# Kernel tuning notes

Measured on AMD Instinct MI355X. Metric: run time of the kernel, lower is better.

Reference implementation:

```python
import jax
import jax.numpy as jnp
from jax import lax

D_MODEL = 1024
BATCH = 4
SEQ = 4096
DEPTH = 2
DEC_BATCH = 32
DEC_SEQ = 8
PAST_LEN = 8192
PAGE_SIZE = 128

HEAD_DIM = 64
A_HEADS = D_MODEL // (2 * HEAD_DIM)
DIL_PAIRS = ((128, 1), (512, 4), (2048, 16))
DIL_MAX = 2048
RNN_WIDTH = D_MODEL // 2
RNN_BLOCKS = RNN_WIDTH // HEAD_DIM
CONV_W = 4
LRU_C = 8.0
C_HEADS = D_MODEL // HEAD_DIM
C_KV_HEADS = C_HEADS // 4
CMP_LEN = 32
CMP_STRIDE = 16
SEL_BLOCK = 64
SEL_TOP = 16
WIN = 512
FFN_HIDDEN = -(-8 * D_MODEL // (3 * 256)) * 256
N_EVEN = (DEPTH + 1) // 2
N_ODD = DEPTH // 2
A_WIDTH = A_HEADS * HEAD_DIM
AB_IN = 3 * A_WIDTH + 2 * RNN_WIDTH
AB_MIX = A_WIDTH + RNN_WIDTH
C_Q = C_HEADS * HEAD_DIM
C_KV = 2 * C_KV_HEADS * HEAD_DIM
C_IN = C_Q + 3 * C_KV + 3 * C_HEADS
DIL_Q_BLOCK = 128
SEL_Q_BLOCK = 64
WIN_Q_BLOCK = 128
NEG = -1e30
FORCE_BONUS = 1e3
EPS = 1e-6


def _rms_norm(x, g):
    xf = x.astype(jnp.float32)
    y = xf * lax.rsqrt(jnp.mean(xf * xf, axis=-1, keepdims=True) + EPS) * g.astype(jnp.float32)
    return y.astype(x.dtype)


def _alibi_slopes(n):
    return 2.0 ** (-8.0 * jnp.arange(1, n + 1, dtype=jnp.float32) / n)


def _masked_softmax(s, mask):
    s = jnp.where(mask, s, NEG)
    m = jnp.max(s, axis=-1, keepdims=True)
    p = jnp.where(mask, jnp.exp(s - m), 0.0)
    return p / jnp.maximum(jnp.sum(p, axis=-1, keepdims=True), 1e-30)


def _blocked_map(fn, q, pos, block):
    b, t = q.shape[0], q.shape[1]
    if t <= block or t % block:
        return fn((q, pos))
    nb = t // block
    qb = jnp.moveaxis(q.reshape((b, nb, block) + q.shape[2:]), 1, 0)
    out = lax.map(fn, (qb, pos.reshape(nb, block)))

    def unblock(o):
        o = jnp.moveaxis(o, 0, 1)
        return o.reshape((b, t) + o.shape[3:])
    return jax.tree_util.tree_map(unblock, out)


def _gather_pages(pool, page_table):
    rows = pool[page_table]
    return rows.reshape((page_table.shape[0], -1) + pool.shape[2:])


def _dilated_attention(q, kv_ctx, q_off):
    slopes = _alibi_slopes(A_HEADS)
    scale = HEAD_DIM ** -0.5

    def block_fn(args):
        qb, qc = args
        lses, outs = [], []
        for window, dil in DIL_PAIRS:
            dist = jnp.arange(window // dil + 1) * dil
            idx = qc[:, None] - dist[None, :]
            kvg = jnp.take(kv_ctx, jnp.maximum(idx, 0), axis=1)
            s = jnp.einsum('bthd,btkhd->bhtk', qb, kvg[:, :, :, 0], preferred_element_type=jnp.float32) * scale
            s = s - slopes[:, None, None] * dist.astype(jnp.float32)
            s = jnp.where(idx >= 0, s, NEG)
            m = jnp.max(s, axis=-1, keepdims=True)
            p = jnp.exp(s - m)
            l = jnp.sum(p, axis=-1, keepdims=True)
            outs.append(jnp.einsum('bhtk,btkhd->bthd', p / l, kvg[:, :, :, 1].astype(jnp.float32)))
            lses.append(jnp.swapaxes((m + jnp.log(l))[..., 0], 1, 2))
        wts = jax.nn.softmax(jnp.stack(lses), axis=0)[..., None]
        return jnp.sum(wts * jnp.stack(outs), axis=0).astype(qb.dtype)

    pos = q_off + jnp.arange(q.shape[1])
    return _blocked_map(block_fn, q, pos, DIL_Q_BLOCK)


def _rg_lru(xr, gate, conv_prev, h_prev, conv_w, conv_b, gate_a_w, gate_a_b, gate_x_w, gate_x_b, lru_lambda):
    b, t, _ = xr.shape
    xin = jnp.concatenate([conv_prev.astype(xr.dtype), xr], axis=1)
    xc = conv_b + sum(xin[:, k:k + t] * conv_w[k] for k in range(CONV_W))
    xb = xc.reshape(b, t, RNN_BLOCKS, RNN_WIDTH // RNN_BLOCKS)
    rg = jax.nn.sigmoid((jnp.einsum('btni,nij->btnj', xb, gate_a_w).reshape(b, t, RNN_WIDTH) + gate_a_b).astype(jnp.float32))
    ig = jax.nn.sigmoid((jnp.einsum('btni,nij->btnj', xb, gate_x_w).reshape(b, t, RNN_WIDTH) + gate_x_b).astype(jnp.float32))
    log_a = -LRU_C * rg * jax.nn.softplus(-lru_lambda.astype(jnp.float32))
    a = jnp.exp(log_a)
    u = jnp.sqrt(-jnp.expm1(2.0 * log_a)) * ig * xc.astype(jnp.float32)

    def step(hc, au):
        hc = au[0] * hc + au[1]
        return hc, hc
    h_last, hs = lax.scan(step, h_prev.astype(jnp.float32), (jnp.swapaxes(a, 0, 1), jnp.swapaxes(u, 0, 1)))
    y = jnp.swapaxes(hs, 0, 1) * jax.nn.gelu(gate.astype(jnp.float32))
    return y.astype(xr.dtype), xin[:, t:], h_last.astype(h_prev.dtype)


def _mixer_ab(h, w_in, w_out, conv_w, conv_b, gate_a_w, gate_a_b, gate_x_w, gate_x_b, lru_lambda, kv_buf, conv_prev, h_prev):
    b, t, _ = h.shape
    proj = h @ w_in
    q = proj[..., :A_WIDTH].reshape(b, t, A_HEADS, HEAD_DIM)
    kv = proj[..., A_WIDTH:3 * A_WIDTH].reshape(b, t, 2, A_HEADS, HEAD_DIM)
    xr = proj[..., 3 * A_WIDTH:3 * A_WIDTH + RNN_WIDTH]
    gate = proj[..., 3 * A_WIDTH + RNN_WIDTH:]
    if kv_buf is None:
        ctx, keep = kv, min(DIL_MAX, t)
    else:
        ctx, keep = jnp.concatenate([kv_buf.astype(kv.dtype), kv], axis=1), kv_buf.shape[1]
    o_att = _dilated_attention(q, ctx, ctx.shape[1] - t)
    o_rnn, new_conv, new_h = _rg_lru(xr, gate, conv_prev, h_prev, conv_w, conv_b, gate_a_w, gate_a_b, gate_x_w, gate_x_b, lru_lambda)
    y = jnp.concatenate([o_att.reshape(b, t, A_WIDTH), o_rnn], axis=-1) @ w_out
    return y, ctx[:, ctx.shape[1] - keep:], new_conv, new_h


def _compress(ctx, w_cmp, pe_cmp):
    b, tc = ctx.shape[:2]
    n_r = CMP_LEN // CMP_STRIDE
    n_ch = tc // CMP_STRIDE
    n_c = n_ch - n_r + 1
    chunks = ctx[:, :n_ch * CMP_STRIDE].reshape((b, n_ch, CMP_STRIDE) + ctx.shape[2:])
    w = w_cmp.reshape(n_r, CMP_STRIDE, 2, HEAD_DIM, HEAD_DIM)
    out = jnp.einsum('lcd,lcde->ce', pe_cmp, w_cmp)[None, None, :, None, :]
    for i in range(n_r):
        out = out + jnp.einsum('bnscgd,scde->bncge', chunks[:, i:i + n_c], w[i])
    end = jnp.arange(n_c) * CMP_STRIDE + CMP_LEN - 1
    return out.astype(ctx.dtype), end


def _cmp_to_sel(n_c, n_sel):
    cs = jnp.arange(n_c)[:, None] * CMP_STRIDE
    ss = jnp.arange(n_sel)[None, :] * SEL_BLOCK
    ov = jnp.minimum(cs + CMP_LEN, ss + SEL_BLOCK) - jnp.maximum(cs, ss)
    return jnp.maximum(ov, 0).astype(jnp.float32) / CMP_STRIDE


def _band_attention(q, kv_ctx, q_off, slopes):
    scale = HEAD_DIM ** -0.5
    kv_pad = jnp.pad(kv_ctx, ((0, 0), (WIN, 0), (0, 0), (0, 0), (0, 0)))

    def block_fn(args):
        qb, qc = args
        tb = qb.shape[1]
        kvb = lax.dynamic_slice_in_dim(kv_pad, qc[0], tb + WIN, axis=1)
        kc = qc[0] - WIN + jnp.arange(tb + WIN)
        dist = qc[:, None] - kc[None, :]
        ok = (dist >= 0) & (dist <= WIN) & (kc >= 0)[None, :]
        s = jnp.einsum('btgrd,bsgd->bgrts', qb, kvb[:, :, 0], preferred_element_type=jnp.float32) * scale
        s = s - slopes[:, :, None, None] * dist.astype(jnp.float32)
        p = _masked_softmax(s, ok)
        return jnp.einsum('bgrts,bsgd->btgrd', p, kvb[:, :, 1])

    pos = q_off + jnp.arange(q.shape[1])
    return _blocked_map(block_fn, q, pos, WIN_Q_BLOCK)


def _mixer_nsa(h, w_in, w_out, w_cmp, pe_cmp, past_cmp, past_sel, win_buf):
    b, t, _ = h.shape
    g, r = C_KV_HEADS, C_HEADS // C_KV_HEADS
    scale = HEAD_DIM ** -0.5
    slopes = _alibi_slopes(C_HEADS).reshape(g, r)
    proj = h @ w_in
    q = proj[..., :C_Q].reshape(b, t, g, r, HEAD_DIM)
    kv_cmp, kv_sel, kv_win = [proj[..., C_Q + i * C_KV:C_Q + (i + 1) * C_KV].reshape(b, t, 2, g, HEAD_DIM) for i in range(3)]
    gates = jax.nn.sigmoid(proj[..., C_Q + 3 * C_KV:].astype(jnp.float32)).reshape(b, t, g, r, 3)
    if past_cmp is None:
        ctx_cmp, ctx_sel = kv_cmp, kv_sel
    else:
        ctx_cmp = jnp.concatenate([past_cmp.astype(kv_cmp.dtype), kv_cmp], axis=1)
        ctx_sel = jnp.concatenate([past_sel.astype(kv_sel.dtype), kv_sel], axis=1)
    if win_buf is None:
        ctx_win, keep = kv_win, min(WIN, t)
    else:
        ctx_win, keep = jnp.concatenate([win_buf.astype(kv_win.dtype), kv_win], axis=1), win_buf.shape[1]
    tc = ctx_cmp.shape[1]
    pos = (tc - t) + jnp.arange(t)
    kvc, cmp_end = _compress(ctx_cmp, w_cmp, pe_cmp)
    kc, vc = kvc[:, :, 0], kvc[:, :, 1]
    n_c = kvc.shape[1]
    n_sel = -(-tc // SEL_BLOCK)
    n_top = min(SEL_TOP, n_sel)
    sel_blocks = jnp.pad(ctx_sel, ((0, 0), (0, n_sel * SEL_BLOCK - tc), (0, 0), (0, 0), (0, 0)))
    sel_blocks = sel_blocks.reshape(b, n_sel, SEL_BLOCK, 2, g, HEAD_DIM).transpose(0, 4, 1, 2, 3, 5)
    cmp2sel = _cmp_to_sel(n_c, n_sel)
    bi = jnp.arange(b)[:, None, None, None]
    gi = jnp.arange(g)[None, :, None, None]
    blk = jnp.arange(n_sel)
    tok_off = jnp.arange(SEL_BLOCK)

    def block_fn(args):
        qb, qp = args
        tb = qb.shape[1]
        s = jnp.einsum('btgrd,bngd->bgrtn', qb, kc, preferred_element_type=jnp.float32) * scale
        s = s - slopes[:, :, None, None] * (qp[:, None] - cmp_end[None, :]).astype(jnp.float32)
        p = _masked_softmax(s, cmp_end[None, :] <= qp[:, None])
        o_cmp = jnp.einsum('bgrtn,bngd->btgrd', p, vc)
        imp = jnp.einsum('bgrtn,nj->bgtj', p, cmp2sel)
        cb = qp // SEL_BLOCK
        blk_ok = blk[None, :] <= cb[:, None]
        forced = (blk[None, :] == 0) | (blk[None, :] == cb[:, None]) | (blk[None, :] == cb[:, None] - 1)
        score = jnp.where(blk_ok, imp + FORCE_BONUS * forced.astype(jnp.float32), NEG)
        top_s, top_i = lax.top_k(score, n_top)
        kvs = sel_blocks[bi, gi, top_i]
        tok = top_i[..., None] * SEL_BLOCK + tok_off
        ok = (top_s > 0.5 * NEG)[..., None] & (tok <= qp[None, None, :, None, None])
        ks = kvs[..., 0, :].reshape(b, g, tb, n_top * SEL_BLOCK, HEAD_DIM)
        vs = kvs[..., 1, :].reshape(b, g, tb, n_top * SEL_BLOCK, HEAD_DIM)
        dist = (qp[None, None, :, None, None] - tok).reshape(b, g, tb, n_top * SEL_BLOCK)
        s2 = jnp.einsum('btgrd,bgtkd->bgrtk', qb, ks, preferred_element_type=jnp.float32) * scale
        s2 = s2 - slopes[None, :, :, None, None] * dist[:, :, None].astype(jnp.float32)
        p2 = _masked_softmax(s2, ok.reshape(b, g, tb, n_top * SEL_BLOCK)[:, :, None])
# ... rest of the reference not shown
```

## Files before the change

### kernel.hip

```cpp
#include <hip/hip_runtime.h>
#include <cstdio>
#include <cstdint>
#include <type_traits>

#define LAS __attribute__((address_space(3)))
#define GAS __attribute__((address_space(1)))
typedef unsigned short bf16_t;
typedef short bf16x8 __attribute__((ext_vector_type(8)));
typedef short s16x4 __attribute__((ext_vector_type(4)));
typedef float f32x2 __attribute__((ext_vector_type(2)));
typedef float f32x4 __attribute__((ext_vector_type(4)));
typedef float f32x16 __attribute__((ext_vector_type(16)));
typedef unsigned u32x2 __attribute__((ext_vector_type(2)));
typedef unsigned u32x4 __attribute__((ext_vector_type(4)));
typedef __bf16 bf16x2_t __attribute__((ext_vector_type(2)));

constexpr int D = 1024, BP = 4, SEQ = 4096, MP = BP * SEQ, BS = 32, TS = 8, MS = BS * TS, M = MP + MS;
constexpr int PAST = 8192, PAGE = 128, NPG = PAST / PAGE;
constexpr int AB_IN = 2560, C_IN = 2608, C_IN_PAD = 2816, FF = 2816, FF2 = 2 * FF;
constexpr int DIL_KEEP = 2048, WIN = 512;
constexpr int NCP = 255, NCS = 511;
constexpr float EPS = 1e-6f;
constexpr float LOG2E = 1.4426950408889634f;
constexpr float C_SCALE2 = 0.125f * LOG2E;
// ... 462 lines not shown
#undef OROW
        }
    }
}
constexpr int NDC = BS * 255, NWC = BS * 32;
__device__ __forceinline__ void copy_item(const Frame& F, int ci) {
    const float* src; float* dst; const int lane = F.lane; bool half2 = true;
    if (ci < NDC) { const int b = ci / 255, ch = ci % 255; src = (const float*)F.a->in[2] + ((size_t)b * 2048 + 8) * 1024 + (size_t)ch * 8192; dst = F.out + O_DILS + (size_t)b * 2048 * 1024 + (size_t)ch * 8192; }
    else { const int c2 = ci - NDC, b = c2 >> 5, ch = c2 & 31; src = (const float*)F.a->in[5] + ((size_t)b * 512 + 8) * 512 + (size_t)ch * 8192; dst = F.out + O_WINS + (size_t)b * 512 * 512 + (size_t)ch * 8192; half2 = ch < 31; }
    f32x4 v[32];
#pragma unroll
    for (int j = 0; j < 16; ++j) v[j] = __builtin_nontemporal_load((const f32x4*)src + j * 64 + lane);
    if (half2) {
#pragma unroll
        for (int j = 16; j < 32; ++j) v[j] = __builtin_nontemporal_load((const f32x4*)src + j * 64 + lane); }
#pragma unroll
    for (int j = 0; j < 16; ++j) __builtin_nontemporal_store(v[j], (f32x4*)dst + j * 64 + lane);
    if (half2) {
#pragma unroll
        for (int j = 16; j < 32; ++j) __builtin_nontemporal_store(v[j], (f32x4*)dst + j * 64 + lane); }
}

namespace pg8 {
struct GatedOrder : StaticOrder {
    unsigned* flag; unsigned need; unsigned* bar;
    __device__ __forceinline__ void a_ready(const Unit& u) const {
        if (u.pm == MP / BM) {
            XB_SPIN(xb_ld(flag) < need, bar);
            __builtin_amdgcn_fence(__ATOMIC_ACQUIRE, "agent");
            asm volatile("s_waitcnt vmcnt(0)" ::: "memory");
        }
    }
};
__device__ __forceinline__ float row_rstd(const float* ssp, int row) {
    const f32x4* p = (const f32x4*)(ssp + (size_t)row * 16);
    const f32x4 a = p[0], b = p[1], c = p[2], d = p[3];
    const float s = ((a.x + a.y) + (a.z + a.w)) + ((b.x + b.y) + (b.z + b.w)) + ((c.x + c.y) + (c.z + c.w)) + ((d.x + d.y) + (d.z + d.w));
    return __builtin_amdgcn_rsqf(s * (1.f / D) + EPS);
}
__device__ __forceinline__ void unpack8(const bf16x8& v, f32x4& a, f32x4& b) {
    const u32x4 w = __builtin_bit_cast(u32x4, v);
    a = (f32x4){__uint_as_float(w.x << 16), __uint_as_float(w.x & 0xffff0000u), __uint_as_float(w.y << 16), __uint_as_float(w.y & 0xffff0000u)};
    b = (f32x4){__uint_as_float(w.z << 16), __uint_as_float(w.z & 0xffff0000u), __uint_as_float(w.w << 16), __uint_as_float(w.w & 0xffff0000u)};
}
template <bool RES_BF16, bool OUT_F32 = false>
struct EpiRes {
    static constexpr bool PERM = true, AFTER_DRAIN = false;
    const float* resF; bf16_t* Yb; float* Yf; float* ssp;
    __device__ __forceinline__ void operator()(const Acc& acc, const Unit& u, int wr, int wc, int fr, int fq) const {
        const int cb = u.pn * BM + wc * 32 + 8 * fq;
#pragma unroll
        for (int ai = 0; ai < 2; ++ai)
#pragma unroll
            for (int m = 0; m < 4; ++m) {
                const int row = u.pm * BM + ai * HALF + wr * 64 + m * 16 + fr;
                float ss = 0.f;
#pragma unroll
                for (int bj = 0; bj < 2; ++bj) {
                    const int col = cb + bj * HALF;
                    f32x4 r0, r1;
                    if (RES_BF16) unpack8(*(const bf16x8*)(Yb + (size_t)row * D + col), r0, r1);
                    else { r0 = *(const f32x4*)(resF + (size_t)row * D + col); r1 = *(const f32x4*)(resF + (size_t)row * D + col + 4); }
                    const f32x4 y0 = acc[ai][bj][m][0] + r0, y1 = acc[ai][bj][m][1] + r1;
                    if (OUT_F32) { float* yp = Yf + (size_t)row * D + col; *(f32x4*)yp = y0; *(f32x4*)(yp + 4) = y1; }
                    else *(bf16x8*)(Yb + (size_t)row * D + col) = pack8(y0, y1);
                    ss += (y0.x * y0.x + y0.y * y0.y) + (y0.z * y0.z + y0.w * y0.w) + (y1.x * y1.x + y1.y * y1.y) + (y1.z * y1.z + y1.w * y1.w);
// ... 49 lines not shown
        for (int bj = 0; bj < 2; ++bj) { g[bj][0] = *(const f32x4*)(gain + cb + bj * HALF); g[bj][1] = *(const f32x4*)(gain + cb + bj * HALF + 4); }
#pragma unroll
        for (int ai = 0; ai < 2; ++ai)
#pragma unroll
            for (int m = 0; m < 4; ++m) { const int rl = ai * HALF + wr * 64 + m * 16 + fr; const float rs = S[rl]; float* op = out + (size_t)(u.pm * BM + rl) * D + cb;
#pragma unroll
                for (int bj = 0; bj < 2; ++bj) { *(f32x4*)(op + bj * HALF) = acc[ai][bj][m][0] * rs * g[bj][0]; *(f32x4*)(op + bj * HALF + 4) = acc[ai][bj][m][1] * rs * g[bj][1]; } }
        asm volatile("s_waitcnt lgkmcnt(0)" ::: "memory"); __builtin_amdgcn_s_barrier(); asm volatile("" ::: "memory");
    }
};
struct EpiSlab {
    static constexpr bool PERM = true, AFTER_DRAIN = false;
    float* slab;
    __device__ __forceinline__ void operator()(const Acc& acc, const Unit& u, int wr, int wc, int fr, int fq) const {
        const int cb = u.pn * BM + wc * 32 + 8 * fq;
#pragma unroll
        for (int ai = 0; ai < 2; ++ai)
#pragma unroll
            for (int m = 0; m < 4; ++m) { float* rp = slab + (size_t)(ai * HALF + wr * 64 + m * 16 + fr) * D;
#pragma unroll
                for (int bj = 0; bj < 2; ++bj) { *(f32x4*)(rp + cb + bj * HALF) = acc[ai][bj][m][0]; *(f32x4*)(rp + cb + bj * HALF + 4) = acc[ai][bj][m][1]; } }
    }
};
struct EpiUp {
    static constexpr bool PERM = true, AFTER_DRAIN = false;
    const float* ssp; bf16_t* H;
    __device__ __forceinline__ void operator()(const Acc& acc, const Unit& u, int wr, int wc, int fr, int fq) const {
        const int col = u.pn * HALF + wc * 32 + 8 * fq;
#pragma unroll
        for (int ai = 0; ai < 2; ++ai)
#pragma unroll
            for (int m = 0; m < 4; ++m) {
                const int row = u.pm * BM + ai * HALF + wr * 64 + m * 16 + fr;
                const float rs = row_rstd(ssp, row);
                f32x4 h[2];
#pragma unroll
                for (int n = 0; n < 2; ++n) {
                    const f32x4 a = acc[ai][0][m][n] * rs, b = acc[ai][1][m][n] * rs;
#pragma unroll
                    for (int e = 0; e < 4; ++e) h[n][e] = a[e] * b[e] * __builtin_amdgcn_rcpf(1.f + __expf(-a[e]));
                }
                *(bf16x8*)(H + (size_t)row * FF + col) = pack8(h[0], h[1]);
            }
    }
};
struct EpiIn1 {
    static constexpr bool PERM = true, AFTER_DRAIN = false;
    const float* ssp; bf16_t* Q1; bf16_t* KVSEL; bf16_t* KVWIN; float* G1; float* out;
    __device__ __forceinline__ void operator()(const Acc& acc, const Unit& u, int wr, int wc, int fr, int fq) const {
        const int pn = u.pn;
#pragma unroll
        for (int ai = 0; ai < 2; ++ai)
#pragma unroll
            for (int m = 0; m < 4; ++m) {
                const int row = u.pm * BM + ai * HALF + wr * 64 + m * 16 + fr;
                const float rs = row_rstd(ssp, row);
                const bool smp = row >= MP; const int b = smp ? (row - MP) >> 3 : row >> 12, t = smp ? (row - MP) & 7 : row & 4095;
#pragma unroll
                for (int bj = 0; bj < 2; ++bj) {
                    const int lc = bj * HALF + wc * 32 + 8 * fq;
                    const f32x4 v0 = acc[ai][bj][m][0] * rs, v1 = acc[ai][bj][m][1] * rs;
                    if (pn < 4) { *(bf16x8*)(Q1 + (size_t)row * D + pn * 256 + lc) = pack8(v0 * C_SCALE2, v1 * C_SCALE2); }
                    else if (pn < 6) { const int col = (pn - 4) * 256 + lc;
                        float* o = smp ? out + O_CMPS + (size_t)(row - MP) * 512 + col : out + O_CMPP + (size_t)row * 512 + col;
                        *(f32x4*)o = v0; *(f32x4*)(o + 4) = v1; }
                    else if (pn < 8) { const int col = (pn - 6) * 256 + lc;
                        float* o = smp ? out + O_SELS + (size_t)(row - MP) * 512 + col : out + O_SELP + (size_t)row * 512 + col;
                        *(f32x4*)o = v0; *(f32x4*)(o + 4) = v1;
                        if (!smp) *(bf16x8*)(KVSEL + (size_t)row * 512 + col) = pack8(v0, v1); }
                    else if (pn < 10) { const int col = (pn - 8) * 256 + lc;
                        if (!smp) *(bf16x8*)(KVWIN + (size_t)row * 512 + col) = pack8(v0, v1);
                        float* o = nullptr;
                        if (smp) o = out + O_WINS + (size_t)(b * 512 + 504 + t) * 512 + col;
                        else if (t >= SEQ - WIN) o = out + O_WINP + (size_t)(b * 512 + t - (SEQ - WIN)) * 512 + col;
                        if (o) { *(f32x4*)o = v0; *(f32x4*)(o + 4) = v1; } }
                    else { if (lc < 48) { f32x4 s0, s1;
#pragma unroll
                            for (int e = 0; e < 4; ++e) { s0[e] = __builtin_amdgcn_rcpf(1.f + __expf(-v0[e])); s1[e] = __builtin_amdgcn_rcpf(1.f + __expf(-v1[e])); }
                            float* o = G1 + (size_t)row * 48 + lc; *(f32x4*)o = s0; *(f32x4*)(o + 4) = s1; } }
                }
            }
    }
};
}

template <typename T> struct Src;
template <> struct Src<bf16_t> { typedef bf16x8 raw;
    static __device__ __forceinline__ raw ld(const bf16_t* p) { return *(const bf16x8*)p; }
    static __device__ __forceinline__ bf16x8 cv(const raw& r) { return r; } };
// ... 94 lines not shown
#pragma unroll
                for (int r = 0; r < 16; ++r) s[r] -= sh;
                if (MODE == 0) {
#pragma unroll
                    for (int r = 0; r < 16; ++r) { A.o0[r] *= alpha; A.o1[r] *= alpha; } }
            }
            float ps = 0.f;
#pragma unroll
            for (int r = 0; r < 16; ++r) { s[r] = __builtin_amdgcn_exp2f(s[r]); ps += s[r]; }
            A.l += swap32_sum(ps);
        }
        if (MODE != 1) {
            const bf16x8 pf0 = pack_p(s, 0), pf1 = pack_p(s, 8);
            pv_tile(A.o0, A.o1, vf, pf0, pf1);
        }
        asm volatile("" ::: "memory");
    };
    raw_t krA[4], vrA[4];
    int t = t_end - 1;
    loads(krA, vrA, t);
    if (PFD == 2) {
        raw_t krB[4], vrB[4];
        if (t - 1 >= t_begin) loads(krB, vrB, t - 1);
        while (t >= t_begin) {
            tile(t, krA, vrA, t - 2);
            if (t - 1 < t_begin) break;
            tile(t - 1, krB, vrB, t - 3);
            t -= 2;
        }
    } else {
        for (; t >= t_begin; --t) tile(t, krA, vrA, t - 1);
    }
}
template <int KS, bool CHECK>
__device__ __forceinline__ void bias_mask(f32x16& s, float dq, float nslope2, float lo, float hi_, int hi, float base = 0.f) {
    const float dq2 = dq - (float)(KS * 4 * hi);
#pragma unroll
    for (int r = 0; r < 16; ++r) {
        const float d = dq2 - (float)(KS * ((r & 3) + 8 * (r >> 2)));
        float x = __builtin_fmaf(d, nslope2, s[r] + base);
        asm volatile("" : "+v"(x));
        if (CHECK) { const bool ok = (d >= lo) & (d <= hi_); s[r] = ok ? x : NEG_INF; } else s[r] = x;
    }
}

__device__ __forceinline__ void store_o(bf16_t* orow, const f32x16& o0, const f32x16& o1, float sc, int hi) {
#pragma unroll
    for (int i = 0; i < 4; ++i) {
        u32x2 w; w.x = cvtpk(o0[4 * i] * sc, o0[4 * i + 1] * sc); w.y = cvtpk(o0[4 * i + 2] * sc, o0[4 * i + 3] * sc); *(u32x2*)(orow + 8 * i + 4 * hi) = w;
        u32x2 x; x.x = cvtpk(o1[4 * i] * sc, o1[4 * i + 1] * sc); x.y = cvtpk(o1[4 * i + 2] * sc, o1[4 * i + 3] * sc); *(u32x2*)(orow + 32 + 8 * i + 4 * hi) = x;
    }
}

__device__ __forceinline__ void dil_item_prompt(const Frame& F, int item) {
    const int lane = F.lane, r32 = lane & 31, hi = lane >> 5;
    const int j = item & 7, blk = (item >> 3) & 15, h = (item >> 7) & 7, b = item >> 10;
    const int q0 = blk * 256 + j, q = q0 + 8 * r32;
    const bf16_t* QD = (const bf16_t*)(F.ws + WS_QD); const bf16_t* KVD = (const bf16_t*)(F.ws + WS_KVD);
    const size_t rb = (size_t)b * SEQ;
    bf16x8 qf[4];
#pragma unroll
    for (int d0 = 0; d0 < 4; ++d0) qf[d0] = *(const bf16x8*)(QD + (rb + q) * 512 + h * 64 + 16 * d0 + 8 * hi);
    const float nslope2 = -__builtin_amdgcn_exp2f(-(float)(h + 1)) * LOG2E; const bool par = (r32 & 1) != 0;
    const bf16_t* Kb = KVD + rb * 1024 + h * 64;
    AttnAcc A; acc_init(A);
    LAS unsigned char* vt = F.wscr;
#define DIL_BRANCH(ST, K0, NT, WINDOW, PAR) do { \
        const int need_ = -(K0) - 31 - q0 / (ST); const int tb_ = need_ <= 0 ? 0 : (need_ + 31) >> 5; \
        auto rp = [&](int t, int key) -> const bf16_t* { int pos = q0 + (ST) * ((K0) + 32 * t + key); pos = pos < 0 ? 0 : (pos > SEQ - 1 ? SEQ - 1 : pos); return Kb + (size_t)pos * 1024; }; \
        auto mk = [&](int t, f32x16& s, float sh) { \
            const int tb = q0 + (ST) * ((K0) + 32 * t);                      \
            const float dq = (float)(q - tb); const float lim = fminf((float)(WINDOW), (float)q); \
            bias_mask<(ST), true>(s, dq, nslope2, 0.f, lim, hi, sh); \
            if (PAR) { _Pragma("unroll") for (int r = 0; r < 16; ++r) { const bool keep = (r & 1) ? par : !par; s[r] = keep ? s[r] : NEG_INF; } } }; \
        attn_run<bf16_t, 0, 512, 2>(A, qf, tb_, (NT), vt, lane, rp, mk); } while (0)
// ... 80 lines not shown
            const int a = 4 * mt + a4, ch = ch0 + 8 * a, rb = a4 * 4;
            const f32x4 vba = *(const f32x4*)(ba + ch), vbx = *(const f32x4*)(bx + ch), vc8 = *(const f32x4*)(c8 + ch);
            f32x4 av, uv;
#pragma unroll
            for (int e = 0; e < 4; ++e) {
                const float rg = __builtin_amdgcn_rcpf(1.f + __expf(-(ga[rb + e] + vba[e])));
                const float ig = __builtin_amdgcn_rcpf(1.f + __expf(-(gx[rb + e] + vbx[e])));
                const float la = -rg * vc8[e];
                av[e] = __expf(la);
                uv[e] = __builtin_amdgcn_sqrtf(fmaxf(1.f - av[e] * av[e], 0.f)) * ig * xc[a][e];
            }
            if (valid) { *(f32x4*)(AU + ch) = av; *(f32x4*)(AU + 512 + ch) = uv; }
            if (!SAMPLE) {
#pragma unroll
                for (int sft = 1; sft < 32; sft <<= 1) {
                    const bool upper = (r32 & sft) != 0;
#pragma unroll
                    for (int e = 0; e < 4; ++e) {
                        const float pa = __shfl_xor(av[e], sft), pu = __shfl_xor(uv[e], sft);
                        const float nu = upper ? av[e] * pu + uv[e] : pa * uv[e] + pu;
                        av[e] = av[e] * pa; uv[e] = nu;
                    }
                }
                if (r32 == 0) { float* ag = (float*)(F.ws + WS_AGG) + (size_t)tile * 1024; *(f32x4*)(ag + ch) = av; *(f32x4*)(ag + 512 + ch) = uv; }
            }
            __builtin_amdgcn_sched_barrier(0);
        }
    }
}
__device__ __forceinline__ float gelu_tanh(float x) { const float z = 0.7978845608028654f * (x + 0.044715f * x * x * x); const float e = __expf(2.f * z); return 0.5f * x * (2.f - 2.f * __builtin_amdgcn_rcpf(e + 1.f)); }
template <bool SAMPLE>
__device__ __forceinline__ void rglru_scan_item(const Frame& F, int item) {
    const int lane = F.lane, n = item & 7, tile = item >> 3;
    const int b = SAMPLE ? tile : tile >> 7, tt = SAMPLE ? 0 : tile & 127;
    const int ch = 64 * n + lane;
    constexpr int NT = SAMPLE ? 8 : 32;
    const size_t row0 = SAMPLE ? (size_t)MP + b * 8 : (size_t)b * SEQ + tt * 32;
    const float* AU = (const float*)(F.ws + WS_AU) + row0 * 1024 + ch; const bf16_t* GT = (const bf16_t*)(F.ws + WS_GT) + row0 * 512 + ch;
    bf16_t* O = (bf16_t*)(F.ws + WS_O) + row0 * D + 512 + ch;
    float av[NT], uv[NT], gv[NT];
#pragma unroll
    for (int i = 0; i < NT; ++i) { av[i] = AU[(size_t)i * 1024]; uv[i] = AU[(size_t)i * 1024 + 512]; gv[i] = bf2f(GT[(size_t)i * 512]); }
    float h;
    if (SAMPLE) h = ((const float*)F.a->in[4])[b * 512 + ch];
    else { h = 0.f; const float* ag = (const float*)(F.ws + WS_AGG) + (size_t)(b * 128) * 1024 + ch;
        int c = 0;
        for (; c + 32 <= tt; c += 32) { float pa[32], ph[32];
#pragma unroll
            for (int k = 0; k < 32; ++k) { pa[k] = ag[(size_t)(c + k) * 1024]; ph[k] = ag[(size_t)(c + k) * 1024 + 512]; }
#pragma unroll
            for (int k = 0; k < 32; ++k) h = pa[k] * h + ph[k]; }
        if (c < tt) { float pa[32], ph[32];
#pragma unroll
            for (int k = 0; k < 32; ++k) { const int cc = c + k < tt ? c + k : 0; pa[k] = ag[(size_t)cc * 1024]; ph[k] = ag[(size_t)cc * 1024 + 512]; }
#pragma unroll
            for (int k = 0; k < 32; ++k) { const bool on = c + k < tt; h = on ? pa[k] * h + ph[k] : h; } }
    }
    float y[NT];
#pragma unroll
    for (int i = 0; i < NT; ++i) { h = av[i] * h + uv[i]; y[i] = h * gelu_tanh(gv[i]); }
#pragma unroll
    for (int i = 0; i < NT; ++i) O[(size_t)i * D] = (bf16_t)(cvtpk(y[i], 0.f) & 0xffffu);
    if (SAMPLE) F.out[O_RNNS + b * 512 + ch] = h;
    else if (tt == 127) F.out[O_RNNP + b * 512 + ch] = h;
}

template <bool SAMPLE, bool SPLIT = false>
__device__ __forceinline__ void compress_item(const Frame& F, int item) {
    const int lane = F.lane, r32 = lane & 31, hi = lane >> 5;
    constexpr int NTL = SAMPLE ? 64 : 32, NC = SAMPLE ? NCS : NCP;
    const int c = item & 1, nt = (item >> 1) % NTL, b = (item >> 1) / NTL;
    const int lg = lane >> 4, lch = lane & 15;
    const int* pt = (const int*)F.a->in[8] + b * NPG;
    const float* rbase[9];
#pragma unroll
    for (int j = 0; j < 9; ++j) { int ch = nt * 8 + j; ch = ch < NC ? ch : NC;
        if (SAMPLE) { const int pg = pt[ch >> 3]; rbase[j] = (const float*)F.a->in[6] + ((size_t)pg * PAGE + (ch & 7) * 16) * 512 + c * 256 + lane * 4; }
        else rbase[j] = F.out + O_CMPP + ((size_t)b * SEQ + ch * 16) * 512 + c * 256 + lane * 4; }
    const bf16_t* WF = (const bf16_t*)(F.ws + WS_WCT) + (size_t)c * 32 * 4 * 2 * 512 + lane * 8;
    LAS unsigned char* xt = F.wscr;
    f32x4 xr[9], xq[9];
#define CMP_LOAD(X, l_) do { _Pragma("unroll") for (int j = 0; j < 9; ++j) X[j] = SAMPLE ? __builtin_nontemporal_load((const f32x4*)(rbase[j] + (size_t)(l_) * 512)) : *(const f32x4*)(rbase[j] + (size_t)(l_) * 512); } while (0)
#define CMP_STEP(X, l_, NEXT_OK, lnext_) do { \
        LAS unsigned char* img = xt + ((l_) & 1) * 4608; \
        _Pragma("unroll") for (int j = 0; j < 9; ++j) { const int q = 4 * j + lg; u32x2 w; w.x = cvtpk(X[j][0], X[j][1]); w.y = cvtpk(X[j][2], X[j][3]); \
            *(LAS u32x2*)(img + q * 128 + (((lch >> 1) ^ ((q >> 1) & 7)) * 16) + (lch & 1) * 8) = w; } \
        if (NEXT_OK) CMP_LOAD(X, lnext_); \
        asm volatile("s_waitcnt lgkmcnt(0)" ::: "memory"); \
        _Pragma("unroll") for (int k4 = 0; k4 < 4; ++k4) { \
            const bf16x8 x0 = *(const LAS bf16x8*)(img + r32 * 128 + (((2 * k4 + hi) ^ ((r32 >> 1) & 7)) * 16)); \
            const bf16x8 x1 = *(const LAS bf16x8*)(img + (r32 + 4) * 128 + (((2 * k4 + hi) ^ (((r32 + 4) >> 1) & 7)) * 16)); \
            const bf16x8 w0 = *(const bf16x8*)(WF + (size_t)(((l_) * 4 + k4) * 2 + 0) * 512), w1 = *(const bf16x8*)(WF + (size_t)(((l_) * 4 + k4) * 2 + 1) * 512); \
            const bf16x8 w2 = *(const bf16x8*)(WF + (size_t)((((l_) + 16) * 4 + k4) * 2 + 0) * 512), w3 = *(const bf16x8*)(WF + (size_t)((((l_) + 16) * 4 + k4) * 2 + 1) * 512); \
            a0 = __builtin_amdgcn_mfma_f32_32x32x16_bf16(w0, x0, a0, 0, 0, 0); \
            a1 = __builtin_amdgcn_mfma_f32_32x32x16_bf16(w1, x0, a1, 0, 0, 0); \
            a0 = __builtin_amdgcn_mfma_f32_32x32x16_bf16(w2, x1, a0, 0, 0, 0); \
            a1 = __builtin_amdgcn_mfma_f32_32x32x16_bf16(w3, x1, a1, 0, 0, 0); } \
// ... 36 lines not shown
        }
    }
}

constexpr int WS_IMP = 8448, WS_SELM = WS_IMP + 8 * 132 * 4, WS_BLIST = WS_SELM + 8 * 4 * 8, WS_OT = 13568, WS_PT = WS_OT + 4096;
static_assert(KT_OFF + 4096 <= WS_IMP && WS_BLIST + 132 * 4 <= WS_OT && WS_PT + 256 <= WSCR, "per-wave scratch map");
template <bool SAMPLE>
__device__ __forceinline__ void nsa_item(const Frame& F, int item) {
    typedef typename std::conditional<SAMPLE, float, bf16_t>::type KT;
    const int lane = F.lane, r32 = lane & 31, hi = lane >> 5, qi = r32 >> 2, r = r32 & 3;
    const int g = item & 3, qt = SAMPLE ? 0 : (item >> 2) & 511, b = SAMPLE ? item >> 2 : item >> 11;
    const int t0 = 8 * qt, qp = SAMPLE ? PAST + qi : t0 + qi, qp_max = SAMPLE ? PAST + 7 : t0 + 7;
    const size_t row = SAMPLE ? (size_t)MP + b * 8 + qi : (size_t)b * SEQ + t0 + qi;
    const int head = 4 * g + r;
    const float nslope2 = -__builtin_amdgcn_exp2f(-0.5f * (float)(head + 1)) * LOG2E;
    const bf16_t* Q1 = (const bf16_t*)(F.ws + WS_Q1);
    bf16x8 qf[4];
#pragma unroll
    for (int d0 = 0; d0 < 4; ++d0) qf[d0] = *(const bf16x8*)(Q1 + row * D + head * 64 + 16 * d0 + 8 * hi);
    const float* gp = (const float*)(F.ws + WS_G1) + row * 48 + head * 3;
    const float g_cmp = gp[0], g_sel = gp[1], g_win = gp[2];
    LAS unsigned char* vt = F.wscr;
    LAS float* imp = (LAS float*)(F.wscr + WS_IMP);
    LAS unsigned long long* selm = (LAS unsigned long long*)(F.wscr + WS_SELM);
    LAS int* blist = (LAS int*)(F.wscr + WS_BLIST);
    constexpr int NC = SAMPLE ? NCS : NCP, NCH = SAMPLE ? 3 : 1;
    LAS u32x2* otl = (LAS u32x2*)(F.wscr + WS_OT) + lane;
    for (int i = lane; i < 8 * 132; i += 64) imp[i] = 0.f;

    const bf16_t* KC = SAMPLE ? (const bf16_t*)(F.ws + WS_KCS) + (size_t)b * 512 * 512 + g * 64 : (const bf16_t*)(F.ws + WS_KCP) + (size_t)b * 256 * 512 + g * 64;
    const int ncv = qp_max >= 31 ? (((qp_max - 31) >> 4) + 1 < NC ? ((qp_max - 31) >> 4) + 1 : NC) : 0;
    const int nct = (ncv + 31) >> 5;
    auto rpc = [&](int t, int key) -> const bf16_t* { int n = 32 * t + key; n = n < NC ? n : NC - 1; return KC + (size_t)n * 512; };
    auto mkc = [&](int t, f32x16& s, float sh) { bias_mask<16, true>(s, (float)(qp - 31 - 512 * t), nslope2, 0.f, 1e30f, hi, sh); };
    AttnAcc A; acc_init(A);
    attn_run<bf16_t, 1, 256>(A, qf, 0, nct, vt, lane, rpc, mkc);
    {
        A.m = (A.m == NEG_INF) ? 0.f : A.m; A.l = A.l > 0.f ? 1.f / A.l : 0.f;
        auto hkc = [&](int t, const f32x16& p) {
#pragma unroll
            for (int i = 0; i < 4; ++i) {
                float p3 = p[4 * i + 3]; float a = 2.f * ((p[4 * i] + p[4 * i + 1]) + p[4 * i + 2]) + p3;
                a += __shfl_xor(a, 1); a += __shfl_xor(a, 2); p3 += __shfl_xor(p3, 1); p3 += __shfl_xor(p3, 2);
                if (r == 0) { const int J = 8 * t + 2 * i + hi; __hip_atomic_fetch_add(&imp[J * 8 + qi], a, __ATOMIC_RELAXED, __HIP_MEMORY_SCOPE_WORKGROUP); __hip_atomic_fetch_add(&imp[(J + 1) * 8 + qi], p3, __ATOMIC_RELAXED, __HIP_MEMORY_SCOPE_WORKGROUP); }
            } };
        attn_run<bf16_t, 2, 256>(A, qf, 0, nct, vt, lane, rpc, mkc, hkc);
#pragma unroll
        for (int j = 0; j < 4; ++j) {
            u32x2 w; w.x = cvtpk(A.o0[4 * j] * g_cmp, A.o0[4 * j + 1] * g_cmp); w.y = cvtpk(A.o0[4 * j + 2] * g_cmp, A.o0[4 * j + 3] * g_cmp); otl[64 * j] = w;
            u32x2 x; x.x = cvtpk(A.o1[4 * j] * g_cmp, A.o1[4 * j + 1] * g_cmp); x.y = cvtpk(A.o1[4 * j + 2] * g_cmp, A.o1[4 * j + 3] * g_cmp); otl[64 * (4 + j)] = x; }
    }
    asm volatile("s_waitcnt lgkmcnt(0)" ::: "memory");
    const int cb = qp_max >> 6;
    for (int idx = lane; idx < 8 * (cb + 1); idx += 64) { const int j = idx >> 3; if (j == 0 || j >= cb - 1) imp[idx] += 1000.f; }
    asm volatile("s_waitcnt lgkmcnt(0)" ::: "memory");
    {
        f32x4 sj[NCH][2]; int rank[NCH][8];
#pragma unroll
        for (int c2 = 0; c2 < NCH; ++c2) { int j = lane + 64 * c2; j = j <= cb ? j : cb; sj[c2][0] = *(const LAS f32x4*)(imp + j * 8); sj[c2][1] = *(const LAS f32x4*)(imp + j * 8 + 4);
#pragma unroll
            for (int q = 0; q < 8; ++q) rank[c2][q] = 0; }
#pragma unroll 2
        for (int i = 0; i <= cb; ++i) {
            const f32x4 v0 = *(const LAS f32x4*)(imp + i * 8), v1 = *(const LAS f32x4*)(imp + i * 8 + 4);
#pragma unroll
            for (int c2 = 0; c2 < NCH; ++c2) { const bool lower = i < lane + 64 * c2;
#pragma unroll
// ... 2 lines not shown
        }
#pragma unroll
        for (int c2 = 0; c2 < NCH; ++c2) { const bool cand = lane + 64 * c2 <= cb;
#pragma unroll
            for (int q = 0; q < 8; ++q) { const unsigned long long mask = __ballot(cand && rank[c2][q] < 16); if (lane == 0) selm[q * 4 + c2] = mask; } }
    }
    asm volatile("s_waitcnt lgkmcnt(0)" ::: "memory");
    unsigned long long mym0 = 0ull, mym1 = 0ull, mym2 = 0ull; int nblk = 0;
#pragma unroll
    for (int c2 = 0; c2 < NCH; ++c2) { const unsigned long long mine = selm[qi * 4 + c2]; unsigned long long u = 0;
        if (c2 == 0) mym0 = mine; else if (c2 == 1) mym1 = mine; else mym2 = mine;
#pragma unroll
        for (int q = 0; q < 8; ++q) u |= selm[q * 4 + c2];
        const int j = lane + 64 * c2; const bool in = (u >> lane) & 1ull;
        const int pos = nblk + __popcll(u & ((1ull << lane) - 1ull));
        if (in) blist[pos] = j;
        nblk += __popcll(u); }
    asm volatile("s_waitcnt lgkmcnt(0)" ::: "memory");
    nblk = __builtin_amdgcn_readfirstlane(nblk);
    {
        const KT* sbase; LAS int* pt = (LAS int*)(F.wscr + WS_PT);
        if constexpr (SAMPLE) { pt[lane] = ((const int*)F.a->in[8])[b * NPG + lane]; asm volatile("s_waitcnt lgkmcnt(0)" ::: "memory"); }
        if constexpr (SAMPLE) sbase = (const float*)F.a->in[7] + g * 64; else sbase = (const bf16_t*)(F.ws + WS_KVSEL) + (size_t)b * SEQ * 512 + g * 64;
        const float* snew = F.out + O_SELS + (size_t)b * 8 * 512 + g * 64;
        auto rps = [&](int t, int key) -> const KT* {
            const int J = blist[t >> 1]; const int tok = 64 * J + 32 * (t & 1) + key;
            if constexpr (SAMPLE) { const int tk = tok < PAST ? tok : PAST - 1; const int pg = pt[tk >> 7]; const KT* p0 = sbase + ((size_t)pg * PAGE + (tk & 127)) * 512;
                int i2 = tok - PAST; i2 = i2 < 0 ? 0 : (i2 > 7 ? 7 : i2); const KT* p1 = (const KT*)(snew + (size_t)i2 * 512); return tok < PAST ? p0 : p1; }
            else return sbase + (size_t)tok * 512; };
        auto mks = [&](int t, f32x16& s, float sh) {
            const int J = blist[t >> 1]; bool sel = (mym0 >> (J & 63)) & 1ull; if constexpr (SAMPLE) { const bool s1 = (mym1 >> (J & 63)) & 1ull, s2 = (mym2 >> (J & 63)) & 1ull; sel = J < 64 ? sel : (J < 128 ? s1 : s2); } const int tb = 64 * J + 32 * (t & 1);
            const float base = sel ? sh : NEG_INF, dq = (float)(qp - tb);
            if (J < cb) bias_mask<1, false>(s, dq, nslope2, 0.f, 0.f, hi, base);
            else bias_mask<1, true>(s, dq, nslope2, 0.f, 1e30f, hi, base); };
        acc_init(A);
        attn_run<KT, 0, 256, SAMPLE ? 1 : 2>(A, qf, 0, 2 * nblk, vt, lane, rps, mks);
        const float sc = g_sel / fmaxf(A.l, 1e-30f);
#pragma unroll
        for (int j = 0; j < 4; ++j) {
            const u32x2 a = otl[64 * j], c = otl[64 * (4 + j)];
            u32x2 w; w.x = cvtpk(A.o0[4 * j] * sc + __uint_as_float(a.x << 16), A.o0[4 * j + 1] * sc + __uint_as_float(a.x & 0xffff0000u)); w.y = cvtpk(A.o0[4 * j + 2] * sc + __uint_as_float(a.y << 16), A.o0[4 * j + 3] * sc + __uint_as_float(a.y & 0xffff0000u)); otl[64 * j] = w;
            u32x2 x; x.x = cvtpk(A.o1[4 * j] * sc + __uint_as_float(c.x << 16), A.o1[4 * j + 1] * sc + __uint_as_float(c.x & 0xffff0000u)); x.y = cvtpk(A.o1[4 * j + 2] * sc + __uint_as_float(c.y << 16), A.o1[4 * j + 3] * sc + __uint_as_float(c.y & 0xffff0000u)); otl[64 * (4 + j)] = x; }
    }
    {
        acc_init(A);
        if constexpr (SAMPLE) {
            const float* wc = (const float*)F.a->in[5] + (size_t)b * 512 * 512 + g * 64; const float* wn = F.out + O_WINS + (size_t)b * 512 * 512 + g * 64;
            auto rpw = [&](int t, int key) -> const float* { int c = 32 * t + key; c = c > 519 ? 519 : c; return c < 512 ? wc + (size_t)c * 512 : wn + (size_t)(c - 8) * 512; };
            auto mkw = [&](int t, f32x16& s, float sh) { bias_mask<1, true>(s, (float)(512 + qi - 32 * t), nslope2, 0.f, (float)WIN, hi, sh); };
            attn_run<float, 0, 256>(A, qf, 0, 17, vt, lane, rpw, mkw);
        } else {
            const bf16_t* wb = (const bf16_t*)(F.ws + WS_KVWIN) + (size_t)b * SEQ * 512 + g * 64;
            const int tlo = (t0 - WIN > 0 ? t0 - WIN : 0) >> 5, thi = (t0 + 7) >> 5;
            auto rpw = [&](int t, int key) -> const bf16_t* { return wb + (size_t)(32 * t + key) * 512; };
            auto mkw = [&](int t, f32x16& s, float sh) { const float dq = (float)(qp - 32 * t);
                if (32 * t + 31 <= t0 && 32 * t >= t0 + 7 - WIN) bias_mask<1, false>(s, dq, nslope2, 0.f, 0.f, hi, sh);
                else bias_mask<1, true>(s, dq, nslope2, 0.f, (float)WIN, hi, sh); };
            attn_run<bf16_t, 0, 256, 2>(A, qf, tlo, thi + 1, vt, lane, rpw, mkw);
        }
        const float sc = g_win / fmaxf(A.l, 1e-30f);
#pragma unroll
        for (int j = 0; j < 4; ++j) { const u32x2 a = otl[64 * j], c = otl[64 * (4 + j)];
            A.o0[4 * j] = A.o0[4 * j] * sc + __uint_as_float(a.x << 16); A.o0[4 * j + 1] = A.o0[4 * j + 1] * sc + __uint_as_float(a.x & 0xffff0000u);
            A.o0[4 * j + 2] = A.o0[4 * j + 2] * sc + __uint_as_float(a.y << 16); A.o0[4 * j + 3] = A.o0[4 * j + 3] * sc + __uint_as_float(a.y & 0xffff0000u);
            A.o1[4 * j] = A.o1[4 * j] * sc + __uint_as_float(c.x << 16); A.o1[4 * j + 1] = A.o1[4 * j + 1] * sc + __uint_as_float(c.x & 0xffff0000u);
            A.o1[4 * j + 2] = A.o1[4 * j + 2] * sc + __uint_as_float(c.y << 16); A.o1[4 * j + 3] = A.o1[4 * j + 3] * sc + __uint_as_float(c.y & 0xffff0000u); }
    }
// ... 83 lines not shown
        pg8::EpiIn0 E{(bf16_t*)(ws + WS_QD), (bf16_t*)(ws + WS_KVD), (float*)(ws + WS_XR), (bf16_t*)(ws + WS_GT), out};
        pg8::gemm_phase<pg8::EpiIn0, pg8::StaticOrder, true, true>(F.lds, g, S, E);
        {
            constexpr int units = (M / 256) * (AB_IN / 256); const int nfull = units % F.G, nbg = nfull ? F.G - nfull : F.G;
            const int me = (int)blockIdx.x - (F.G - nbg);
            if (me >= 0) { __syncthreads(); for (int it = WT_T4 + me * NWAVES + F.wave; it < WT_T9; it += nbg * NWAVES) weight_transpose_item(F, it); }
        }
        if ((int)blockIdx.x == F.G - 1 && F.wave < 2) {
            const float* pp = (const float*)(ws + WS_PETP) + (size_t)F.wave * 32 * 64 + F.lane; float acc = 0.f;
#pragma unroll
            for (int l = 0; l < 32; ++l) acc += pp[l * 64];
            ((float*)(ws + WS_PET))[F.wave * 64 + F.lane] = acc;
        }
    }
    SEAM(1);
    if (IN(2)) { PH_BEGIN
        constexpr int ND = 32, NGL = 256, NL = ND + NGL * 6 + 32;
        unsigned* qc = ctl + CW_Q2 + 64 * ((int)blockIdx.x & 7); const int shard = (int)blockIdx.x & 7;
        for (int k = (int)__builtin_amdgcn_readfirstlane(q_issue(qc, F.lane)); k < NL; ) {
            const unsigned tk = q_issue(qc, F.lane);
            Frame Fi = F; { size_t zz = 0; asm volatile("" : "+s"(zz)); Fi.ws += zz; Fi.out += zz; }
            if (k < ND) dil_item_sample(Fi, k * 8 + shard);
            else if (k >= ND + NGL * 6) rglru_gates_item<true>(Fi, (k - ND - NGL * 6) * 8 + shard);
            else { const int i2 = k - ND, gl = i2 / 6, slot = i2 - gl * 6;
                if (slot < 2) compress_item<true>(Fi, (2 * gl + slot) * 8 + shard);
                else { const int kd = 2 * gl + (slot & 1);
                    const int item = (((kd >> 3) * 8 + shard) << 3) | (kd & 7);
                    if (slot < 4) dil_item_prompt(Fi, item); else rglru_gates_item<false>(Fi, item); } }
            k = (int)__builtin_amdgcn_readfirstlane(tk);
        }
    }
    SEAM(2);
    if (IN(3)) { PH_BEGIN
        for (int it = F.gw; it < 4096 + 256; it += F.NGW) {
            if (it < 2048) rglru_scan_item<false>(F, it);
            else if (it < 4096) { const int tile = it >> 3; rglru_scan_item<false>(F, ((((tile >> 7) << 7) | (127 - (tile & 127))) << 3) | (it & 7)); }
            else rglru_scan_item<true>(F, it - 4096); }
    }
    SEAM(3);
    if (IN(4)) { PH_BEGIN GEMM_N1024(ws + WS_O, ws + WS_WOUT0, D, (const float*)args.in[0], false); }
    SEAM(4);
    if (IN(6)) { PH_BEGIN
        DEFERRED_SAMPLE(ws + WS_O, ws + WS_WOUT0, D, (const float*)args.in[1], (bf16_t*)(ws + WS_XN), norm_ffn, 0);
        pg8::Gemm g{(const bf16_t*)(ws + WS_XN), (const bf16_t*)(ws + WS_W13_0), M, FF2, D, D};
        GATED_ORDER(S, M, FF2, D, 0);
        pg8::EpiUp E{ssp, (bf16_t*)(ws + WS_H)};
        pg8::gemm_phase<pg8::EpiUp, pg8::GatedOrder, true, true>(F.lds, g, S, E);
    }
    SEAM(6);
    if (IN(7)) { PH_BEGIN GEMM_N1024(ws + WS_H, ws + WS_W2_0, FF, nullptr, true); }
    SEAM(7);
    if (IN(9)) { PH_BEGIN
        DEFERRED_SAMPLE(ws + WS_H, ws + WS_W2_0, FF, out + O_YS, (bf16_t*)(ws + WS_XN), norm_mix + D, 1);
        pg8::Gemm g{(const bf16_t*)(ws + WS_XN), (const bf16_t*)(ws + WS_WIN1), M, C_IN_PAD, D, D};
        GATED_ORDER(S, M, C_IN_PAD, FF, 1);
        pg8::EpiIn1 E{ssp, (bf16_t*)(ws + WS_Q1), (bf16_t*)(ws + WS_KVSEL), (bf16_t*)(ws + WS_KVWIN), (float*)(ws + WS_G1), out};
        pg8::gemm_phase<pg8::EpiIn1, pg8::GatedOrder, true, true>(F.lds, g, S, E);
    }
    SEAM(9);
    if (IN(10)) { PH_BEGIN
        for (int it = (int)blockIdx.x; it < 4 * 8 * 8; it += F.G) compress_item<false, true>(F, it);
    }
    SEAM(10);
    if (IN(11)) { PH_BEGIN
        unsigned* qc = ctl + CW_Q9 + 64 * ((int)blockIdx.x & 7); const int shard = (int)blockIdx.x & 7;
        if (F.wave >= 6) for (int it = (int)blockIdx.x * 2 + (F.wave - 6); it < NDC + NWC; it += 2 * F.G) copy_item(F, it);
        for (int it = q_item(q_issue(qc, F.lane), shard); it < 128 + 8192; ) {
            const unsigned tk = q_issue(qc, F.lane);
            if (it < 128) nsa_item<true>(F, it);
            else { const int p = it - 128, qt = 511 - (p >> 4), bg = p & 15; nsa_item<false>(F, ((bg >> 2) << 11) | (qt << 2) | (bg & 3)); }
// ... 71 lines not shown
```

Baseline: 1.662 ms.

## Distribute row rstd via permlane swaps, simplify masks, halve RG-LRU scan items

```diff
diff --git a/kernel.hip b/kernel.hip
--- a/kernel.hip
+++ b/kernel.hip
@@ -518,6 +518,13 @@
         }
     }
 };
+__device__ __forceinline__ float row_rstd_q(const float* ssp, int row, int fq) {
+    const f32x4 a = *(const f32x4*)(ssp + (size_t)row * 16 + fq * 4);
+    float t = (a.x + a.y) + (a.z + a.w);
+    { auto rr = __builtin_amdgcn_permlane16_swap(__float_as_uint(t), __float_as_uint(t), false, false); t = __uint_as_float(rr[0]) + __uint_as_float(rr[1]); }
+    { auto rr = __builtin_amdgcn_permlane32_swap(__float_as_uint(t), __float_as_uint(t), false, false); t = __uint_as_float(rr[0]) + __uint_as_float(rr[1]); }
+    return __builtin_amdgcn_rsqf(t * (1.f / D) + EPS);
+}
 __device__ __forceinline__ float row_rstd(const float* ssp, int row) {
     const f32x4* p = (const f32x4*)(ssp + (size_t)row * 16);
     const f32x4 a = p[0], b = p[1], c = p[2], d = p[3];
@@ -633,7 +640,7 @@
 #pragma unroll
             for (int m = 0; m < 4; ++m) {
                 const int row = u.pm * BM + ai * HALF + wr * 64 + m * 16 + fr;
-                const float rs = row_rstd(ssp, row);
+                const float rs = row_rstd_q(ssp, row, fq);
                 f32x4 h[2];
 #pragma unroll
                 for (int n = 0; n < 2; ++n) {
@@ -655,7 +662,7 @@
 #pragma unroll
             for (int m = 0; m < 4; ++m) {
                 const int row = u.pm * BM + ai * HALF + wr * 64 + m * 16 + fr;
-                const float rs = row_rstd(ssp, row);
+                const float rs = row_rstd_q(ssp, row, fq);
                 const bool smp = row >= MP; const int b = smp ? (row - MP) >> 3 : row >> 12, t = smp ? (row - MP) & 7 : row & 4095;
 #pragma unroll
                 for (int bj = 0; bj < 2; ++bj) {
@@ -816,7 +823,7 @@
         for (; t >= t_begin; --t) tile(t, krA, vrA, t - 1);
     }
 }
-template <int KS, bool CHECK>
+template <int KS, int CHECK>
 __device__ __forceinline__ void bias_mask(f32x16& s, float dq, float nslope2, float lo, float hi_, int hi, float base = 0.f) {
     const float dq2 = dq - (float)(KS * 4 * hi);
 #pragma unroll
@@ -824,7 +831,7 @@
         const float d = dq2 - (float)(KS * ((r & 3) + 8 * (r >> 2)));
         float x = __builtin_fmaf(d, nslope2, s[r] + base);
         asm volatile("" : "+v"(x));
-        if (CHECK) { const bool ok = (d >= lo) & (d <= hi_); s[r] = ok ? x : NEG_INF; } else s[r] = x;
+        if (CHECK == 1) { const bool ok = (d >= lo) & (d <= hi_); s[r] = ok ? x : NEG_INF; } else if (CHECK == 2) { s[r] = d >= lo ? x : NEG_INF; } else s[r] = x;
     }
 }
 
@@ -971,7 +978,7 @@
 template <bool SAMPLE>
 __device__ __forceinline__ void rglru_scan_item(const Frame& F, int item) {
     const int lane = F.lane, n = item & 7, tile = item >> 3;
-    const int b = SAMPLE ? tile : tile >> 7, tt = SAMPLE ? 0 : tile & 127;
+    const int b = SAMPLE ? tile : tile >> 6, tt = SAMPLE ? 0 : 2 * (tile & 63);
     const int ch = 64 * n + lane;
     constexpr int NT = SAMPLE ? 8 : 32;
     const size_t row0 = SAMPLE ? (size_t)MP + b * 8 : (size_t)b * SEQ + tt * 32;
@@ -998,10 +1005,20 @@
     float y[NT];
 #pragma unroll
     for (int i = 0; i < NT; ++i) { h = av[i] * h + uv[i]; y[i] = h * gelu_tanh(gv[i]); }
+    if (!SAMPLE) {
+        const float* AU2 = AU + (size_t)32 * 1024; const bf16_t* GT2 = GT + (size_t)32 * 512;
+#pragma unroll
+        for (int i = 0; i < NT; ++i) { av[i] = AU2[(size_t)i * 1024]; uv[i] = AU2[(size_t)i * 1024 + 512]; gv[i] = bf2f(GT2[(size_t)i * 512]); }
+#pragma unroll
+        for (int i = 0; i < NT; ++i) O[(size_t)i * D] = (bf16_t)(cvtpk(y[i], 0.f) & 0xffffu);
+#pragma unroll
+        for (int i = 0; i < NT; ++i) { h = av[i] * h + uv[i]; y[i] = h * gelu_tanh(gv[i]); }
+        O += (size_t)32 * D;
+    }
 #pragma unroll
     for (int i = 0; i < NT; ++i) O[(size_t)i * D] = (bf16_t)(cvtpk(y[i], 0.f) & 0xffffu);
     if (SAMPLE) F.out[O_RNNS + b * 512 + ch] = h;
-    else if (tt == 127) F.out[O_RNNP + b * 512 + ch] = h;
+    else if (tt == 126) F.out[O_RNNP + b * 512 + ch] = h;
 }
 
 template <bool SAMPLE, bool SPLIT = false>
@@ -1104,7 +1121,7 @@
     const int ncv = qp_max >= 31 ? (((qp_max - 31) >> 4) + 1 < NC ? ((qp_max - 31) >> 4) + 1 : NC) : 0;
     const int nct = (ncv + 31) >> 5;
     auto rpc = [&](int t, int key) -> const bf16_t* { int n = 32 * t + key; n = n < NC ? n : NC - 1; return KC + (size_t)n * 512; };
-    auto mkc = [&](int t, f32x16& s, float sh) { bias_mask<16, true>(s, (float)(qp - 31 - 512 * t), nslope2, 0.f, 1e30f, hi, sh); };
+    auto mkc = [&](int t, f32x16& s, float sh) { bias_mask<16, 2>(s, (float)(qp - 31 - 512 * t), nslope2, 0.f, 1e30f, hi, sh); };
     AttnAcc A; acc_init(A);
     attn_run<bf16_t, 1, 256>(A, qf, 0, nct, vt, lane, rpc, mkc);
     {
@@ -1173,7 +1190,7 @@
             const int J = blist[t >> 1]; bool sel = (mym0 >> (J & 63)) & 1ull; if constexpr (SAMPLE) { const bool s1 = (mym1 >> (J & 63)) & 1ull, s2 = (mym2 >> (J & 63)) & 1ull; sel = J < 64 ? sel : (J < 128 ? s1 : s2); } const int tb = 64 * J + 32 * (t & 1);
             const float base = sel ? sh : NEG_INF, dq = (float)(qp - tb);
             if (J < cb) bias_mask<1, false>(s, dq, nslope2, 0.f, 0.f, hi, base);
-            else bias_mask<1, true>(s, dq, nslope2, 0.f, 1e30f, hi, base); };
+            else bias_mask<1, 2>(s, dq, nslope2, 0.f, 1e30f, hi, base); };
         acc_init(A);
         attn_run<KT, 0, 256, SAMPLE ? 1 : 2>(A, qf, 0, 2 * nblk, vt, lane, rps, mks);
         const float sc = g_sel / fmaxf(A.l, 1e-30f);
@@ -1323,10 +1340,7 @@
     }
     SEAM(2);
     if (IN(3)) { PH_BEGIN
-        for (int it = F.gw; it < 4096 + 256; it += F.NGW) {
-            if (it < 2048) rglru_scan_item<false>(F, it);
-            else if (it < 4096) { const int tile = it >> 3; rglru_scan_item<false>(F, ((((tile >> 7) << 7) | (127 - (tile & 127))) << 3) | (it & 7)); }
-            else rglru_scan_item<true>(F, it - 4096); }
+        for (int it = F.gw; it < 2048 + 256; it += F.NGW) { if (it < 2048) rglru_scan_item<false>(F, it); else rglru_scan_item<true>(F, it - 2048); }
     }
     SEAM(3);
     if (IN(4)) { PH_BEGIN GEMM_N1024(ws + WS_O, ws + WS_WOUT0, D, (const float*)args.in[0], false); }
```

New measurement: 1.637 ms. About the same (-1.5%).
